# Performance work log

Measured on AMD Instinct MI355X. Metric: run time of the kernel, lower is better.

The kernel has to match this reference:

```python
"""Hybrid decoder layer: parallel stick-breaking attention and forgetting attention (FoX)
branches merged by per-channel sigmoid gates (Griffin-style), followed by a gated MLP
with a causal depthwise convolution (ConvFFN). 16 learned meta tokens are prepended
before the first layer and dropped from the output.

Inputs:  x (BATCH, SEQ, D_MODEL) float32 plus learned parameters.
Output:  (BATCH, SEQ, D_MODEL).
"""
import math
import jax, jax.numpy as jnp
from jax import lax
import numpy as np

D_MODEL = 1024
BATCH = 32
SEQ = 2048
DEPTH = 1

N_META = 16
BLOCK_Q = 128
HEAD_DIM = 64
H_SB = 8
H_FOX = 8
W_SB = H_SB * HEAD_DIM
W_FOX = H_FOX * HEAD_DIM
D_FF = ((8 * D_MODEL // 3 + 127) // 128) * 128
CONV_W = 3
RMS_EPS = 1e-6
IN_SIZES = (W_SB, W_SB, W_SB, W_FOX, W_FOX, W_FOX, H_FOX, D_MODEL, D_MODEL)
IN_COLS = 3 * W_SB + 3 * W_FOX + H_FOX + 2 * D_MODEL


def rmsnorm(x, g):
    xf = x.astype(jnp.float32)
    r = lax.rsqrt(jnp.mean(xf * xf, axis=-1, keepdims=True) + RMS_EPS)
    return (xf * r).astype(x.dtype) * g


def split_heads(t, n_heads):
    b, l, _ = t.shape
    return t.reshape(b, l, n_heads, HEAD_DIM).transpose(0, 2, 1, 3)


def merge_heads(t):
    b, h, l, d = t.shape
    return t.transpose(0, 2, 1, 3).reshape(b, l, h * d)


def query_blocks(total_len):
    bounds = [(0, min(N_META, total_len))]
    for s in range(N_META, total_len, BLOCK_Q):
        bounds.append((s, min(s + BLOCK_Q, total_len)))
    return bounds


def stick_breaking_block(q, k, v, start):
    tq, tk = q.shape[2], k.shape[2]
    z = jnp.einsum('bhqd,bhkd->bhqk', q, k).astype(jnp.float32) / math.sqrt(HEAD_DIM)
    t_idx = start + jnp.arange(tq)[:, None]
    s_idx = jnp.arange(tk)[None, :]
    strict = s_idx < t_idx
    log_beta = jax.nn.log_sigmoid(z)
    log_keep = jnp.where(strict, jax.nn.log_sigmoid(-z), 0.0)
    after = lax.cumsum(log_keep, axis=3, reverse=True) - log_keep
    w = jnp.where(strict, jnp.exp(log_beta + after), 0.0)
    return jnp.einsum('bhqk,bhkd->bhqd', w.astype(v.dtype), v)


def forgetting_block(q, k, v, cum_log_f, start):
    tq, tk = q.shape[2], k.shape[2]
    z = jnp.einsum('bhqd,bhkd->bhqk', q, k).astype(jnp.float32) / math.sqrt(HEAD_DIM)
    z = z + cum_log_f[:, :, start:start + tq, None] - cum_log_f[:, :, None, :tk]
    t_idx = start + jnp.arange(tq)[:, None]
    s_idx = jnp.arange(tk)[None, :]
    z = jnp.where(s_idx <= t_idx, z, -jnp.inf)
    p = jax.nn.softmax(z, axis=-1)
    return jnp.einsum('bhqk,bhkd->bhqd', p.astype(v.dtype), v)


def hybrid_mixer(h, w_in, b_forget, w_branch_sb, w_branch_fox, w_out):
    total_len = h.shape[1]
    proj = h @ w_in
    split_at = np.cumsum(IN_SIZES)[:-1].tolist()
    q_sb, k_sb, v_sb, q_fx, k_fx, v_fx, f_logit, g_sb, g_fx = jnp.split(proj, split_at, axis=-1)
    q_sb, k_sb, v_sb = split_heads(q_sb, H_SB), split_heads(k_sb, H_SB), split_heads(v_sb, H_SB)
    q_fx, k_fx, v_fx = split_heads(q_fx, H_FOX), split_heads(k_fx, H_FOX), split_heads(v_fx, H_FOX)
    log_f = jax.nn.log_sigmoid(f_logit.astype(jnp.float32) + b_forget.astype(jnp.float32))
    cum_log_f = jnp.cumsum(log_f, axis=1).transpose(0, 2, 1)

    out_sb, out_fx = [], []
    for start, end in query_blocks(total_len):
        out_sb.append(stick_breaking_block(q_sb[:, :, start:end], k_sb[:, :, :end], v_sb[:, :, :end], start))
        out_fx.append(forgetting_block(q_fx[:, :, start:end], k_fx[:, :, :end], v_fx[:, :, :end], cum_log_f, start))
    o_sb = merge_heads(jnp.concatenate(out_sb, axis=2))
    o_fx = merge_heads(jnp.concatenate(out_fx, axis=2))

    merged = jax.nn.sigmoid(g_sb) * (o_sb @ w_branch_sb) + jax.nn.sigmoid(g_fx) * (o_fx @ w_branch_fox)
    return merged @ w_out


def conv_ffn(h, w_up, conv_w, w_down):
    total_len = h.shape[1]
    u = h @ w_up
    u_pad = jnp.pad(u, ((0, 0), (CONV_W - 1, 0), (0, 0)))
    uc = sum(conv_w[j] * u_pad[:, j:j + total_len] for j in range(CONV_W))
    a, b = jnp.split(uc, 2, axis=-1)
    return (jax.nn.silu(a) * b) @ w_down


def setup_inputs(seed: int = 0) -> dict:
    key = jax.random.key(seed)
    ks = jax.random.split(key, 14)
    f32 = jnp.float32
    x = jax.random.normal(ks[0], (BATCH, SEQ, D_MODEL), f32)
    meta_tokens = jax.random.normal(ks[1], (N_META, D_MODEL), f32)
    norm_mix_g = 1.0 + 0.02 * jax.random.normal(ks[2], (DEPTH, D_MODEL), f32)
    w_in = jax.random.normal(ks[3], (DEPTH, D_MODEL, IN_COLS), f32) * D_MODEL ** -0.5
    b_forget = jnp.linspace(1.0, 6.0, H_FOX, dtype=f32)[None, :] + 0.1 * jax.random.normal(ks[4], (DEPTH, H_FOX), f32)
    w_branch_sb = jax.random.normal(ks[5], (DEPTH, W_SB, D_MODEL), f32) * W_SB ** -0.5
    w_branch_fox = jax.random.normal(ks[6], (DEPTH, W_FOX, D_MODEL), f32) * W_FOX ** -0.5
    w_out = jax.random.normal(ks[7], (DEPTH, D_MODEL, D_MODEL), f32) * D_MODEL ** -0.5
    norm_ffn_g = 1.0 + 0.02 * jax.random.normal(ks[8], (DEPTH, D_MODEL), f32)
    w_up = jax.random.normal(ks[9], (DEPTH, D_MODEL, 2 * D_FF), f32) * D_MODEL ** -0.5
    conv_w = jax.random.normal(ks[10], (DEPTH, CONV_W, 2 * D_FF), f32) * CONV_W ** -0.5
    w_down = jax.random.normal(ks[11], (DEPTH, D_FF, D_MODEL), f32) * D_FF ** -0.5
    norm_final_g = 1.0 + 0.02 * jax.random.normal(ks[12], (D_MODEL,), f32)
    return {"x": x, "meta_tokens": meta_tokens, "norm_mix_g": norm_mix_g, "w_in": w_in,
            "b_forget": b_forget, "w_branch_sb": w_branch_sb, "w_branch_fox": w_branch_fox,
            "w_out": w_out, "norm_ffn_g": norm_ffn_g, "w_up": w_up, "conv_w": conv_w,
            "w_down": w_down, "norm_final_g": norm_final_g}


def reference(x, meta_tokens, norm_mix_g, w_in, b_forget, w_branch_sb, w_branch_fox,
              w_out, norm_ffn_g, w_up, conv_w, w_down, norm_final_g):
    b = x.shape[0]
    meta = jnp.broadcast_to(meta_tokens[None].astype(x.dtype), (b, N_META, D_MODEL))
    h = jnp.concatenate([meta, x], axis=1)
    for layer in range(DEPTH):
        h = h + hybrid_mixer(rmsnorm(h, norm_mix_g[layer]), w_in[layer], b_forget[layer],
                             w_branch_sb[layer], w_branch_fox[layer], w_out[layer])
        h = h + conv_ffn(rmsnorm(h, norm_ffn_g[layer]), w_up[layer], conv_w[layer], w_down[layer])
    return rmsnorm(h, norm_final_g)[:, N_META:]
```

## Files before the change

kernel.hip:

```cpp
#include <hip/hip_runtime.h>
#include <hip/hip_cooperative_groups.h>
#include <cstdio>
#include <cstdint>
namespace cg = cooperative_groups;

#define LAS __attribute__((address_space(3)))
typedef unsigned short bf16_t;
typedef short bf16x8 __attribute__((ext_vector_type(8)));
typedef short s16x4 __attribute__((ext_vector_type(4)));
typedef float f32x2 __attribute__((ext_vector_type(2)));
typedef float f32x4 __attribute__((ext_vector_type(4)));
typedef float f32x16 __attribute__((ext_vector_type(16)));
typedef unsigned u32x2 __attribute__((ext_vector_type(2)));
typedef unsigned u32x4 __attribute__((ext_vector_type(4)));
typedef __bf16 bf16x2_t __attribute__((ext_vector_type(2)));

constexpr int NB = 32, SEQ = 2048, NMETA = 16, L = SEQ + NMETA, D = 1024, M = NB * L, DFF = 2816;
constexpr int NQKV = 3072, NGATE = 2048, NIN = 5120, INCOLS = 5128, NUP = 2 * DFF;
constexpr float EPS = 1e-6f, LOG2E = 1.4426950408889634f, C2 = 0.125f * LOG2E;
static_assert(M % 256 == 0, "M tiles");

constexpr size_t MiB = 1u << 20;
constexpr size_t WS_SS1 = 0, WS_SS2 = 512 * 1024, WS_FL = 1 * MiB, WS_CUM = 4 * MiB, WS_METAH = 7 * MiB;
constexpr size_t WS_WIN = 10 * MiB, WS_WBSB = 20 * MiB, WS_WBFX = 21 * MiB, WS_WOUT = 22 * MiB, WS_WUP = 24 * MiB, WS_WDN = 35 * MiB;
constexpr size_t WS_XN = 42 * MiB;
constexpr size_t WS_QKV = 172 * MiB;
constexpr size_t WS_G = 560 * MiB;
constexpr size_t WS_END = 818 * MiB;

__device__ __forceinline__ unsigned cvtpk(float lo, float hi) { f32x2 v = {lo, hi}; bf16x2_t b = __builtin_convertvector(v, bf16x2_t); return __builtin_bit_cast(unsigned, b); }
__device__ __forceinline__ float bflo(unsigned u) { return __uint_as_float(u << 16); }
__device__ __forceinline__ float bfhi(unsigned u) { return __uint_as_float(u & 0xffff0000u); }
__device__ __forceinline__ float sigmoid_(float x) { return __builtin_amdgcn_rcpf(1.f + __builtin_amdgcn_exp2f(-LOG2E * x)); }
__device__ __forceinline__ float wave_sum(float v) {
#pragma unroll
    for (int o = 1; o < 64; o <<= 1) v += __shfl_xor(v, o);
    return v;
}

namespace pg8 {
constexpr int BM = 256, BK = 64, HALF = 128, HTB = HALF * BK * 2, STAGE_BYTES = 8 * HTB, NXCD = 8, WGM = 8;
__host__ __device__ __forceinline__ int lds_byte(int r, int c) { const int st = (r >> 4) * 2 + (c >> 5), rr = r & 15, cc = c & 31, ob = rr * 64 + cc * 2; return st * 1024 + (ob ^ (((ob >> 9) & 1) << 5)); }
__host__ __device__ __forceinline__ void stage_rc(int b, int& R, int& C) { const int st = b / 1024, sb = b % 1024, swz = sb ^ (((sb >> 9) & 1) << 5); R = (st >> 1) * 16 + swz / 64; C = (st & 1) * 32 + (swz % 64) / 2; }
__host__ __device__ __forceinline__ int perm32(int rho) { const int n = rho >> 4, i = rho & 15; return 8 * (i >> 2) + 4 * n + (i & 3); }

struct Unit { int pm, pn; };
struct Gemm { const bf16_t* A; const bf16_t* Bt; int lda, K, mstep, moff; };

struct StaticOrder {
    int nM, nN, nwg, G, c;
    __device__ void init(int nM_, int nN_, int G_, int c_) { nM = nM_; nN = nN_; nwg = nM * nN; G = G_; c = c_; }
    __device__ bool next(int i, Unit& u) const {
        const long Lx = (long)i * G + c; if (Lx >= nwg) return false;
        int wgid = (int)Lx; { const int q = nwg / NXCD, r = nwg % NXCD, xcd = wgid % NXCD, off = wgid / NXCD; wgid = (xcd < r ? xcd * (q + 1) : r * (q + 1) + (xcd - r) * q) + off; }
        const int nig = WGM * nN, gid = wgid / nig, fm = gid * WGM, gsz = (nM - fm) < WGM ? (nM - fm) : WGM;
        u.pm = fm + ((wgid % nig) % gsz); u.pn = (wgid % nig) / gsz; return true;
    }
};

template <class Epi>
__device__ __forceinline__ void gemm_phase(LAS unsigned char* lds, const Gemm g, const StaticOrder& S, const Epi& E) {
    const int tid = threadIdx.x, wid = __builtin_amdgcn_readfirstlane(tid >> 6), lane = tid & 63, wr = wid >> 2, wc = wid & 3, fr = lane & 15, fq = lane >> 4;
    const int K = g.K, nt = K / BK, lda = g.lda;
    unsigned voffA[2], voffB[2];
#pragma unroll
    for (int i = 0; i < 2; ++i) { int R, C; stage_rc(tid * 16 + i * 8192, R, C); const int Rb = (R & ~31) + perm32(R & 31);
        voffA[i] = (unsigned)(R * lda + C) * 2u; voffB[i] = (unsigned)(Rb * K + C) * 2u; }
    const size_t kstep = (size_t)(BK * 2);
    const size_t hstA = (size_t)HALF * lda * 2, hstB = (size_t)HALF * K * 2;
    const unsigned ldsw = (unsigned)wid * 1024u;
    const int aoff = lds_byte(wr * 64 + fr, fq * 8), boff = lds_byte(wc * 32 + fr, fq * 8);
#define PG8_SA(b, h) (((b) * 2 + (h)) * HTB)
#define PG8_SB(b, h) ((4 + (b) * 2 + (h)) * HTB)
#define PG8_STAGE(bufoff, gbase, voff) do { _Pragma("unroll") for (int _i = 0; _i < 2; ++_i) \
        __builtin_amdgcn_global_load_lds((const unsigned*)((const char*)(gbase) + (voff)[_i]), (LAS unsigned*)(lds + (bufoff) + ldsw + _i * 8192), 16, 0, 0); } while (0)
#define PG8_LDA(dst, b, h) do { _Pragma("unroll") for (int m = 0; m < 4; ++m) _Pragma("unroll") for (int k = 0; k < 2; ++k) dst[m][k] = *(const LAS bf16x8*)(lds + PG8_SA(b, h) + aoff + m * 2048 + k * 1024); } while (0)
#define PG8_LDB(dst, b, h) do { _Pragma("unroll") for (int n = 0; n < 2; ++n) _Pragma("unroll") for (int k = 0; k < 2; ++k) dst[n][k] = *(const LAS bf16x8*)(lds + PG8_SB(b, h) + boff + n * 2048 + k * 1024); } while (0)
#define PG8_MMA(ai, bj, At, Bt) do { __builtin_amdgcn_s_setprio(1); _Pragma("unroll") for (int m = 0; m < 4; ++m) _Pragma("unroll") for (int n = 0; n < 2; ++n) _Pragma("unroll") for (int k = 0; k < 2; ++k) \
        acc[ai][bj][m][n] = __builtin_amdgcn_mfma_f32_16x16x32_bf16(Bt[n][k], At[m][k], acc[ai][bj][m][n], 0, 0, 0); __builtin_amdgcn_s_setprio(0); } while (0)
#define PG8_WAIT_V(n) asm volatile("s_waitcnt vmcnt(" #n ")" ::: "memory")
#define PG8_WAIT_L(n) asm volatile("s_waitcnt lgkmcnt(" #n ")" ::: "memory")
// ... 68 lines not shown
        const int col0 = wc * 32 + 8 * fq;
#pragma unroll
        for (int ai = 0; ai < 2; ++ai)
#pragma unroll
            for (int m = 0; m < 4; ++m) { bf16_t* rowp = base + (size_t)(row0 + ai * HALF + m * 16) * ldc + col0;
#pragma unroll
                for (int bj = 0; bj < 2; ++bj) { f32x4 v0 = acc[ai][bj][m][0], v1 = acc[ai][bj][m][1];
                    if (gate) {
#pragma unroll
                        for (int j = 0; j < 4; ++j) { v0[j] = sigmoid_(v0[j]); v1[j] = sigmoid_(v1[j]); } }
                    else { v0 = v0 * sc; v1 = v1 * sc; }
                    u32x4 w; w.x = cvtpk(v0[0], v0[1]); w.y = cvtpk(v0[2], v0[3]); w.z = cvtpk(v1[0], v1[1]); w.w = cvtpk(v1[2], v1[3]);
                    *(u32x4*)(rowp + bj * HALF) = w; } }
    }
};
template <int PASS> struct EpiBr {
    const bf16_t* G; bf16_t* MG;
    __device__ __forceinline__ void operator()(const Acc& acc, const Unit& u, int wr, int wc, int fr, int fq) const {
        const int row0 = u.pm * BM + wr * 64 + fr, col0 = u.pn * BM + wc * 32 + 8 * fq;
#pragma unroll
        for (int ai = 0; ai < 2; ++ai)
#pragma unroll
            for (int m = 0; m < 4; ++m) { const size_t row = (size_t)(row0 + ai * HALF + m * 16);
                const bf16_t* gp = G + row * NGATE + PASS * 1024 + col0; bf16_t* mp = MG + row * D + col0;
#pragma unroll
                for (int bj = 0; bj < 2; ++bj) { const u32x4 gv = *(const u32x4*)(gp + bj * HALF); f32x4 v0 = acc[ai][bj][m][0], v1 = acc[ai][bj][m][1];
                    v0[0] *= bflo(gv.x); v0[1] *= bfhi(gv.x); v0[2] *= bflo(gv.y); v0[3] *= bfhi(gv.y); v1[0] *= bflo(gv.z); v1[1] *= bfhi(gv.z); v1[2] *= bflo(gv.w); v1[3] *= bfhi(gv.w);
                    if (PASS == 1) { const u32x4 tv = *(const u32x4*)(mp + bj * HALF);
                        v0[0] += bflo(tv.x); v0[1] += bfhi(tv.x); v0[2] += bflo(tv.y); v0[3] += bfhi(tv.y); v1[0] += bflo(tv.z); v1[1] += bfhi(tv.z); v1[2] += bflo(tv.w); v1[3] += bfhi(tv.w); }
                    u32x4 w; w.x = cvtpk(v0[0], v0[1]); w.y = cvtpk(v0[2], v0[3]); w.z = cvtpk(v1[0], v1[1]); w.w = cvtpk(v1[2], v1[3]);
                    *(u32x4*)(mp + bj * HALF) = w; } }
    }
};
struct EpiOut {
    const float* x; const float* meta; float* out; float* metah; bf16_t* H1B; float* ss1;
    __device__ __forceinline__ void operator()(const Acc& acc, const Unit& u, int wr, int wc, int fr, int fq) const {
        const int row0 = u.pm * BM + wr * 64 + fr, col0 = u.pn * BM + wc * 32 + 8 * fq;
#pragma unroll
        for (int ai = 0; ai < 2; ++ai)
#pragma unroll
            for (int m = 0; m < 4; ++m) { const int row = row0 + ai * HALF + m * 16; const int b = row / L, t = row - b * L;
                const float* hs = (t < NMETA) ? meta + (size_t)t * D : x + ((size_t)b * SEQ + (t - NMETA)) * D;
                float* hd = (t < NMETA) ? metah + ((size_t)b * NMETA + t) * D : out + ((size_t)b * SEQ + (t - NMETA)) * D;
                float ss = 0.f;
#pragma unroll
                for (int bj = 0; bj < 2; ++bj) { const int c = col0 + bj * HALF;
                    const f32x4 h0 = *(const f32x4*)(hs + c), h1 = *(const f32x4*)(hs + c + 4);
                    const f32x4 v0 = acc[ai][bj][m][0] + h0, v1 = acc[ai][bj][m][1] + h1;
                    *(f32x4*)(hd + c) = v0; *(f32x4*)(hd + c + 4) = v1;
                    ss += (v0[0] * v0[0] + v0[1] * v0[1]) + (v0[2] * v0[2] + v0[3] * v0[3]) + (v1[0] * v1[0] + v1[1] * v1[1]) + (v1[2] * v1[2] + v1[3] * v1[3]);
                    u32x4 w; w.x = cvtpk(v0[0], v0[1]); w.y = cvtpk(v0[2], v0[3]); w.z = cvtpk(v1[0], v1[1]); w.w = cvtpk(v1[2], v1[3]);
                    *(u32x4*)(H1B + (size_t)row * D + c) = w; }
                ss += __shfl_xor(ss, 16); ss += __shfl_xor(ss, 32);
                if (fq == 0) atomicAdd(ss1 + row, ss); }
    }
};
__device__ __forceinline__ float fmac_ror1(float acc, float x, float c) { asm("s_nop 1\n\tv_fmac_f32_dpp %0, %1, %2 row_ror:1 row_mask:0xf bank_mask:0xf" : "+v"(acc) : "v"(x), "v"(c)); return acc; }
__device__ __forceinline__ float fmac_ror2(float acc, float x, float c) { asm("s_nop 1\n\tv_fmac_f32_dpp %0, %1, %2 row_ror:2 row_mask:0xf bank_mask:0xf" : "+v"(acc) : "v"(x), "v"(c)); return acc; }
struct EpiUp {
    const float* ss1; const float* convw; bf16_t* ACT; LAS float* halo;
    __device__ __forceinline__ void operator()(Acc& acc, const Unit& u, int wr, int wc, int fr, int fq) const {
        const int R0 = 254 * u.pm - 2;
        unsigned ok1 = 0, ok2 = 0, okst = 0;
#pragma unroll
        for (int ai = 0; ai < 2; ++ai)
#pragma unroll
            for (int m = 0; m < 4; ++m) { const int lr = ai * HALF + wr * 64 + m * 16 + fr, grow = R0 + lr; const bool inr = grow >= 0 && grow < M;
                const float r2 = inr ? __builtin_amdgcn_rsqf(ss1[inr ? grow : 0] * (1.f / D) + EPS) : 0.f;
                const int t = inr ? grow % L : 0;
                if (t >= 1) ok1 |= 1u << (ai * 4 + m); if (t >= 2) ok2 |= 1u << (ai * 4 + m); if (inr && lr >= 2) okst |= 1u << (ai * 4 + m);
#pragma unroll
                for (int bj = 0; bj < 2; ++bj)
#pragma unroll
                    for (int n = 0; n < 2; ++n) acc[ai][bj][m][n] = acc[ai][bj][m][n] * r2; }
        if (fr >= 14) {
#pragma unroll
            for (int ai = 0; ai < 2; ++ai)
#pragma unroll
                for (int bj = 0; bj < 2; ++bj)
#pragma unroll
                    for (int n = 0; n < 2; ++n) *(LAS f32x4*)(halo + ((ai * 2 + wr) * 2 + (fr - 14)) * 256 + bj * HALF + wc * 32 + 8 * fq + 4 * n) = acc[ai][bj][3][n];
        }
        asm volatile("s_waitcnt lgkmcnt(0)" ::: "memory"); __builtin_amdgcn_s_barrier(); asm volatile("" ::: "memory");
        const int chn = u.pn * 128 + wc * 32 + 8 * fq;
#pragma unroll
        for (int bj = 0; bj < 2; ++bj)
#pragma unroll
            for (int n = 0; n < 2; ++n) {
                asm volatile("" ::: "memory");
                const f32x4 c0 = *(const f32x4*)(convw + (size_t)0 * NUP + bj * DFF + chn + 4 * n), c1 = *(const f32x4*)(convw + (size_t)1 * NUP + bj * DFF + chn + 4 * n), c2 = *(const f32x4*)(convw + (size_t)2 * NUP + bj * DFF + chn + 4 * n);
#pragma unroll
                for (int ai = 0; ai < 2; ++ai) {
                    const int idx = ai * 2 + wr;
                    const f32x4 hreg = (idx > 0) ? *(const LAS f32x4*)(halo + ((idx - 1) * 2 + (fr == 15 ? 1 : 0)) * 256 + bj * HALF + wc * 32 + 8 * fq + 4 * n) : (f32x4){0.f, 0.f, 0.f, 0.f};
#pragma unroll
                    for (int m = 3; m >= 0; --m) {
                        const bool t1 = (ok1 >> (ai * 4 + m)) & 1u, t2 = (ok2 >> (ai * 4 + m)) & 1u;
                        const f32x4 cu = acc[ai][bj][m][n]; const f32x4 pv = (m > 0) ? acc[ai][bj][m > 0 ? m - 1 : 0][n] : hreg; f32x4 uc;
#pragma unroll
                        for (int j = 0; j < 4; ++j) { const float x1 = (fr == 15) ? pv[j] : cu[j], x2 = (fr >= 14) ? pv[j] : cu[j];
                            const float c1m = t1 ? c1[j] : 0.f, c0m = t2 ? c0[j] : 0.f;
                            uc[j] = fmac_ror2(fmac_ror1(c2[j] * cu[j], x1, c1m), x2, c0m); }
                        acc[ai][bj][m][n] = uc;
                    }
                }
                asm volatile("" ::: "memory"); __builtin_amdgcn_sched_barrier(0);
            }
#pragma unroll
        for (int ai = 0; ai < 2; ++ai)
#pragma unroll
            for (int m = 0; m < 4; ++m) {
                const f32x4 a0 = acc[ai][0][m][0], a1 = acc[ai][0][m][1], b0 = acc[ai][1][m][0], b1 = acc[ai][1][m][1];
                float v[8];
#pragma unroll
                for (int j = 0; j < 4; ++j) { v[j] = a0[j] * sigmoid_(a0[j]) * b0[j]; v[4 + j] = a1[j] * sigmoid_(a1[j]) * b1[j]; }
                if ((okst >> (ai * 4 + m)) & 1u) { u32x4 w; w.x = cvtpk(v[0], v[1]); w.y = cvtpk(v[2], v[3]); w.z = cvtpk(v[4], v[5]); w.w = cvtpk(v[6], v[7]);
                    const int grow = R0 + ai * HALF + wr * 64 + m * 16 + fr; *(u32x4*)(ACT + (size_t)grow * DFF + chn) = w; }
                __builtin_amdgcn_sched_barrier(0);
            }
    }
};
struct EpiDown {
    float* out; float* ss2;
    __device__ __forceinline__ void operator()(const Acc& acc, const Unit& u, int wr, int wc, int fr, int fq) const {
        const int row0 = u.pm * BM + wr * 64 + fr, col0 = u.pn * BM + wc * 32 + 8 * fq;
#pragma unroll
        for (int ai = 0; ai < 2; ++ai)
#pragma unroll
            for (int m = 0; m < 4; ++m) { const int row = row0 + ai * HALF + m * 16; const int b = row / L, t = row - b * L; const bool real = t >= NMETA;
                const int orow = b * SEQ + (real ? t - NMETA : 0); float* hd = out + (size_t)orow * D; float ss = 0.f;
                if (real) {
#pragma unroll
                    for (int bj = 0; bj < 2; ++bj) { const int c = col0 + bj * HALF;
                        const f32x4 h0 = *(const f32x4*)(hd + c), h1 = *(const f32x4*)(hd + c + 4);
                        const f32x4 v0 = acc[ai][bj][m][0] + h0, v1 = acc[ai][bj][m][1] + h1;
                        *(f32x4*)(hd + c) = v0; *(f32x4*)(hd + c + 4) = v1;
                        ss += (v0[0] * v0[0] + v0[1] * v0[1]) + (v0[2] * v0[2] + v0[3] * v0[3]) + (v1[0] * v1[0] + v1[1] * v1[1]) + (v1[2] * v1[2] + v1[3] * v1[3]); } }
                ss += __shfl_xor(ss, 16); ss += __shfl_xor(ss, 32);
                if (fq == 0 && real) atomicAdd(ss2 + orow, ss); }
    }
};
}

namespace att {
constexpr int SLOT = 16384, LDS_KB = 2 * SLOT;
__device__ __forceinline__ int crow(int r, int hi) { return (r & 3) + 8 * (r >> 2) + 4 * hi; }
__device__ __forceinline__ s16x4 vtr(const LAS unsigned char* p) { return __builtin_bit_cast(s16x4, __builtin_amdgcn_ds_read_tr16_b64_v4i16((LAS s16x4*)p)); }

template <bool FOX>
__device__ __forceinline__ void unit(bf16_t* QKV, const float* cum, int b, int h, int qt0, int nact, int NT, LAS unsigned char* lds) {
    const int tid = threadIdx.x, lane = tid & 63, r32 = lane & 31, hi = lane >> 5; const int wid = __builtin_amdgcn_readfirstlane(tid >> 6);
    const long rowbase = (long)b * L; const int colq = (FOX ? 1536 : 0) + h * 64, colk = colq + 512, colv = colq + 1024;
    const int tw0 = qt0 + 32 * wid, tq = tw0 + r32;
    LAS float* kbs = (LAS float*)(lds + LDS_KB);
    if (FOX) { for (int p = tid; p < 64 * NT; p += 512) { const int t = p - 48; kbs[p] = (t >= 0 && t < L) ? -cum[t] : 0.f; } }
    const int kkK = lane, kkV = 16 * (wid & 3) + (lane >> 2);
    const bf16_t* kcol = QKV + colk + wid * 8; const bf16_t* vcol = QKV + colv + (wid >> 2) * 32 + (lane & 3) * 8;
#define ATT_ISSUE(i, slot) do { const int tk_ = 64 * (i) - 48; int ta_ = tk_ + kkK; ta_ = ta_ < 0 ? 0 : ta_; int tb_ = tk_ + kkV; tb_ = tb_ < 0 ? 0 : tb_; \
        __builtin_amdgcn_global_load_lds((const unsigned*)(kcol + (rowbase + ta_) * NQKV), (LAS unsigned*)(lds + (slot) * SLOT + wid * 1024), 16, 0, 0); \
        __builtin_amdgcn_global_load_lds((const unsigned*)(vcol + (rowbase + tb_) * NQKV), (LAS unsigned*)(lds + (slot) * SLOT + 8192 + wid * 1024), 16, 0, 0); } while (0)
    ATT_ISSUE(FOX ? 0 : NT - 1, 0);
    bf16x8 qr[4];
    { const int tqc = tq < 0 ? 0 : tq; const bf16_t* qp = QKV + (rowbase + tqc) * NQKV + colq + hi * 8;
#pragma unroll
      for (int d0 = 0; d0 < 4; ++d0) qr[d0] = *(const bf16x8*)(qp + d0 * 16); }
    f32x16 o[2]; o[0] = f32x16{}; o[1] = f32x16{};
    float mref = 0.f, lsum = 0.f, carry = 0.f;
    const float him = hi == 0 ? 1.f : 0.f;
    asm volatile("s_waitcnt vmcnt(0) lgkmcnt(0)\n\ts_barrier" ::: "memory");
    for (int s = 0; s < NT; ++s) {
        const int i = FOX ? s : NT - 1 - s;
        if (s + 1 < NT) ATT_ISSUE(FOX ? s + 1 : NT - 2 - s, (s + 1) & 1);
        const int tk0 = 64 * i - 48;
        const bool skip = FOX ? (tk0 > tw0 + 31) : (tk0 >= tw0 + 31);
        if (wid < nact && !skip) {
            const LAS unsigned char* Ks = lds + (s & 1) * SLOT; const LAS unsigned char* Vs = Ks + 8192;
            const bool needmask = (i == 0) || (tk0 + 63 >= tw0);
            f32x16 p0, p1;
            if (FOX) {
#pragma unroll
                for (int g = 0; g < 4; ++g) { const f32x4 a = *(const LAS f32x4*)(kbs + 64 * i + 4 * hi + 8 * g), c = *(const LAS f32x4*)(kbs + 64 * i + 32 + 4 * hi + 8 * g);
#pragma unroll
                    for (int j = 0; j < 4; ++j) { p0[4 * g + j] = a[j] - mref; p1[4 * g + j] = c[j] - mref; } }
            } else { p0 = f32x16{}; p1 = f32x16{}; }
            const LAS unsigned char* kp = Ks + hi * 1024 + r32 * 16;
#pragma unroll
            for (int d0 = 0; d0 < 4; ++d0) { const bf16x8 a0 = *(const LAS bf16x8*)(kp + d0 * 2048), a1 = *(const LAS bf16x8*)(kp + d0 * 2048 + 512);
                p0 = __builtin_amdgcn_mfma_f32_32x32x16_bf16(a0, qr[d0], p0, 0, 0, 0); p1 = __builtin_amdgcn_mfma_f32_32x32x16_bf16(a1, qr[d0], p1, 0, 0, 0); }
            if (FOX) {
                if (needmask) {
#pragma unroll
                    for (int r = 0; r < 16; ++r) { const int tk = tk0 + crow(r, hi); if (!(tk >= 0 && tk <= tq)) p0[r] = -1e30f; if (!(tk + 32 >= 0 && tk + 32 <= tq)) p1[r] = -1e30f; } }
                float rm = p0[0];
#pragma unroll
                for (int r = 1; r < 16; ++r) rm = __builtin_fmaxf(rm, p0[r]);
#pragma unroll
                for (int r = 0; r < 16; ++r) rm = __builtin_fmaxf(rm, p1[r]);
                { auto rr = __builtin_amdgcn_permlane32_swap(__float_as_uint(rm), __float_as_uint(rm), false, false); rm = __builtin_fmaxf(__uint_as_float(rr[0]), __uint_as_float(rr[1])); }
                if (s == 0 || __any(rm > 8.f)) {
                    const float dl = (s == 0) ? rm : __builtin_fmaxf(rm, 0.f); mref += dl;
                    const float f = __builtin_amdgcn_exp2f(-dl); lsum *= f;
#pragma unroll
                    for (int r = 0; r < 16; ++r) { p0[r] -= dl; p1[r] -= dl; o[0][r] *= f; o[1][r] *= f; } }
                float sacc = 0.f;
#pragma unroll
                for (int r = 0; r < 16; ++r) { p0[r] = __builtin_amdgcn_exp2f(p0[r]); p1[r] = __builtin_amdgcn_exp2f(p1[r]); sacc += p0[r] + p1[r]; }
                lsum += sacc;
            } else {
                f32x16 s0, s1;
#pragma unroll
                for (int r = 0; r < 16; ++r) { const float z0 = __builtin_fminf(p0[r], 80.f), z1 = __builtin_fminf(p1[r], 80.f);
                    s0[r] = __builtin_amdgcn_logf(1.f + __builtin_amdgcn_exp2f(z0)); s1[r] = __builtin_amdgcn_logf(1.f + __builtin_amdgcn_exp2f(z1));
                    p0[r] = z0 - s0[r]; p1[r] = z1 - s1[r]; }
                if (needmask) {
#pragma unroll
                    for (int r = 0; r < 16; ++r) { const int tk = tk0 + crow(r, hi); const bool v0 = tk >= 0 && tk < tq, v1 = tk + 32 >= 0 && tk + 32 < tq;
                        s0[r] = v0 ? s0[r] : 0.f; p0[r] = v0 ? p0[r] : -1e30f; s1[r] = v1 ? s1[r] : 0.f; p1[r] = v1 ? p1[r] : -1e30f; } }
                float run = carry;
#pragma unroll
                for (int hf = 1; hf >= 0; --hf)
#pragma unroll
                    for (int g = 3; g >= 0; --g) {
                        f32x16& sp = hf ? s1 : s0; f32x16& pp = hf ? p1 : p0;
                        const float a2 = sp[4 * g + 3], a1 = a2 + sp[4 * g + 2], a0 = a1 + sp[4 * g + 1], G = a0 + sp[4 * g];
                        auto rr = __builtin_amdgcn_permlane32_swap(__float_as_uint(G), __float_as_uint(G), false, false);
                        const float base = run + him * __uint_as_float(rr[1]);
                        pp[4 * g + 3] = __builtin_amdgcn_exp2f(pp[4 * g + 3] - base); pp[4 * g + 2] = __builtin_amdgcn_exp2f(pp[4 * g + 2] - (base + a2));
                        pp[4 * g + 1] = __builtin_amdgcn_exp2f(pp[4 * g + 1] - (base + a1)); pp[4 * g] = __builtin_amdgcn_exp2f(pp[4 * g] - (base + a0));
                        run += __uint_as_float(rr[0]) + __uint_as_float(rr[1]);
                    }
                carry = run;
            }
            u32x4 pw[4];
#pragma unroll
            for (int k = 0; k < 2; ++k) { pw[k] = (u32x4){cvtpk(p0[8 * k], p0[8 * k + 1]), cvtpk(p0[8 * k + 2], p0[8 * k + 3]), cvtpk(p0[8 * k + 4], p0[8 * k + 5]), cvtpk(p0[8 * k + 6], p0[8 * k + 7])};
                pw[2 + k] = (u32x4){cvtpk(p1[8 * k], p1[8 * k + 1]), cvtpk(p1[8 * k + 2], p1[8 * k + 3]), cvtpk(p1[8 * k + 4], p1[8 * k + 5]), cvtpk(p1[8 * k + 6], p1[8 * k + 7])}; }
            const LAS unsigned char* vp = Vs + ((lane >> 4) & 1) * 32 + (lane & 3) * 8 + (4 * hi + ((lane & 15) >> 2)) * 64;
#pragma unroll
            for (int dh = 0; dh < 2; ++dh)
#pragma unroll
                for (int kg = 0; kg < 4; ++kg) { const s16x4 lo = vtr(vp + dh * 4096 + kg * 1024), hh = vtr(vp + dh * 4096 + kg * 1024 + 512);
                    const bf16x8 vf = (bf16x8){lo[0], lo[1], lo[2], lo[3], hh[0], hh[1], hh[2], hh[3]};
                    o[dh] = __builtin_amdgcn_mfma_f32_32x32x16_bf16(vf, __builtin_bit_cast(bf16x8, pw[kg]), o[dh], 0, 0, 0); }
        }
        asm volatile("s_waitcnt vmcnt(0) lgkmcnt(0)\n\ts_barrier" ::: "memory");
    }
#undef ATT_ISSUE
    if (wid < nact) {
        float inv = 1.f;
        if (FOX) { auto rr = __builtin_amdgcn_permlane32_swap(__float_as_uint(lsum), __float_as_uint(lsum), false, false); inv = 1.f / (__uint_as_float(rr[0]) + __uint_as_float(rr[1])); }
        if (tq >= 0) { bf16_t* op = QKV + (rowbase + tq) * NQKV + colq + 4 * hi;
#pragma unroll
            for (int dh = 0; dh < 2; ++dh)
#pragma unroll
                for (int g = 0; g < 4; ++g) { u32x2 w; w.x = cvtpk(o[dh][4 * g] * inv, o[dh][4 * g + 1] * inv); w.y = cvtpk(o[dh][4 * g + 2] * inv, o[dh][4 * g + 3] * inv);
                    *(u32x2*)(op + 32 * dh + 8 * g) = w; } }
    }
}
}

__device__ __forceinline__ void transpose_item(const float* W, int ldw, int K, bf16_t* WT, int k0, int dst0, int src0, const float* kscale, LAS float* scr, int lane) {
#pragma unroll 8
    for (int i = 0; i < 32; ++i) { const int kk = 2 * i + (lane >> 5); float v = W[(size_t)(k0 + kk) * ldw + src0 + (lane & 31)]; if (kscale) v *= kscale[k0 + kk]; scr[kk * 33 + (lane & 31)] = v; }
    asm volatile("s_waitcnt lgkmcnt(0)" ::: "memory");
    const int c = lane & 7;
#pragma unroll
    for (int j = 0; j < 4; ++j) { const int n = (lane >> 3) + 8 * j; const LAS float* s = scr + (8 * c) * 33 + n;
        u32x4 o; o.x = cvtpk(s[0 * 33], s[1 * 33]); o.y = cvtpk(s[2 * 33], s[3 * 33]); o.z = cvtpk(s[4 * 33], s[5 * 33]); o.w = cvtpk(s[6 * 33], s[7 * 33]);
        *(u32x4*)(WT + (size_t)(dst0 + n) * K + k0 + 8 * c) = o; }
    asm volatile("s_waitcnt lgkmcnt(0)" ::: "memory");
}

struct Args { const float *x, *meta, *g1, *w_in, *bf, *wbsb, *wbfx, *wout, *g2, *wup, *convw, *wdown, *gf; float* out; unsigned char* ws; };

constexpr int LDS_BYTES = 147456;
__global__ void __launch_bounds__(512, 2) fwd_mega(Args a) {
    extern __shared__ __attribute__((aligned(16))) unsigned char lds_[];
    LAS unsigned char* lds = (LAS unsigned char*)lds_;
    cg::grid_group grid = cg::this_grid();
    const int tid = threadIdx.x, lane = tid & 63, wave = __builtin_amdgcn_readfirstlane(tid >> 6);
    const int G = gridDim.x, bx = blockIdx.x;
    const int gw = bx * 8 + wave, NGW = G * 8;
    unsigned char* ws = a.ws;
    float* ss1 = (float*)(ws + WS_SS1); float* ss2 = (float*)(ws + WS_SS2); float* fl = (float*)(ws + WS_FL); float* cum = (float*)(ws + WS_CUM); float* metah = (float*)(ws + WS_METAH);
    bf16_t* Win_t = (bf16_t*)(ws + WS_WIN); bf16_t* Wbsb_t = (bf16_t*)(ws + WS_WBSB); bf16_t* Wbfx_t = (bf16_t*)(ws + WS_WBFX); bf16_t* Wout_t = (bf16_t*)(ws + WS_WOUT);
    bf16_t* Wup_t = (bf16_t*)(ws + WS_WUP); bf16_t* Wdn_t = (bf16_t*)(ws + WS_WDN);
    bf16_t* XN = (bf16_t*)(ws + WS_XN); bf16_t* QKV = (bf16_t*)(ws + WS_QKV); bf16_t* GT = (bf16_t*)(ws + WS_G); bf16_t* H1B = GT; bf16_t* ACT = QKV; bf16_t* MG = XN;

    {
        LAS float* scr = (LAS float*)(lds + wave * 8704);
        LAS float* wfl = (LAS float*)(lds + 69632);
        for (int idx = tid; idx < 8192; idx += 512) { const int k = idx >> 3, j = idx & 7; wfl[j * 1024 + k] = a.w_in[(size_t)k * INCOLS + NQKV + j]; }
        for (int i = bx * 512 + tid; i < M; i += G * 512) { ss1[i] = 0.f; if (i < NB * SEQ) ss2[i] = 0.f; }
        constexpr int I_IN = 16 * 160, I_BR = 8 * 32, I_OUT = 16 * 32, I_UP = 16 * 176, I_DN = 44 * 32;
        constexpr int NITEMS = I_IN + 2 * I_BR + I_OUT + I_UP + I_DN;
        for (int it = gw; it < NITEMS; it += NGW) {
            int r = it;
            if (r < I_IN) { const int kb = r / 160, nb = r % 160, d0 = 32 * nb; transpose_item(a.w_in, INCOLS, D, Win_t, 64 * kb, d0, d0 < NQKV ? d0 : d0 + 8, nullptr, scr, lane); continue; } r -= I_IN;
            if (r < I_BR) { const int kb = r / 32, nb = r % 32; transpose_item(a.wbsb, D, 512, Wbsb_t, 64 * kb, 32 * nb, 32 * nb, nullptr, scr, lane); continue; } r -= I_BR;
            if (r < I_BR) { const int kb = r / 32, nb = r % 32; transpose_item(a.wbfx, D, 512, Wbfx_t, 64 * kb, 32 * nb, 32 * nb, nullptr, scr, lane); continue; } r -= I_BR;
            if (r < I_OUT) { const int kb = r / 32, nb = r % 32; transpose_item(a.wout, D, D, Wout_t, 64 * kb, 32 * nb, 32 * nb, nullptr, scr, lane); continue; } r -= I_OUT;
            if (r < I_UP) { const int kb = r / 176, nb = r % 176, d0 = 32 * nb, pn = d0 >> 8, bj = (d0 >> 7) & 1, j = d0 & 127;
                transpose_item(a.wup, NUP, D, Wup_t, 64 * kb, d0, bj * DFF + 128 * pn + j, a.g2, scr, lane); continue; } r -= I_UP;
            { const int kb = r / 32, nb = r % 32; transpose_item(a.wdown, D, DFF, Wdn_t, 64 * kb, 32 * nb, 32 * nb, nullptr, scr, lane); }
        }
        __syncthreads();
        f32x4 gv[4];
#pragma unroll
        for (int j = 0; j < 4; ++j) gv[j] = ((const f32x4*)a.g1)[lane + 64 * j];
        for (int m = gw; m < M; m += NGW) {
            const int b = m / L, t = m - b * L;
            const f32x4* xr = (const f32x4*)((t < NMETA) ? a.meta + (size_t)t * D : a.x + ((size_t)b * SEQ + (t - NMETA)) * D) + lane;
            f32x4 v[4]; float s = 0.f;
#pragma unroll
            for (int j = 0; j < 4; ++j) { v[j] = xr[64 * j]; s += (v[j].x * v[j].x + v[j].y * v[j].y) + (v[j].z * v[j].z + v[j].w * v[j].w); }
            const float r = __builtin_amdgcn_rsqf(wave_sum(s) * (1.f / D) + EPS);
#pragma unroll
            for (int j = 0; j < 4; ++j) v[j] = v[j] * r * gv[j];
            u32x2* o8 = (u32x2*)(XN + (size_t)m * D) + lane;
#pragma unroll
            for (int j = 0; j < 4; ++j) { u32x2 w; w.x = cvtpk(v[j].x, v[j].y); w.y = cvtpk(v[j].z, v[j].w); o8[64 * j] = w; }
            float mine = 0.f;
#pragma unroll
            for (int jj = 0; jj < 8; ++jj) { float d = 0.f;
#pragma unroll
                for (int j = 0; j < 4; ++j) { const f32x4 w = *(const LAS f32x4*)(wfl + jj * 1024 + 4 * (lane + 64 * j)); d += (v[j].x * w.x + v[j].y * w.y) + (v[j].z * w.z + v[j].w * w.w); }
                d = wave_sum(d); if (lane == jj) mine = d; }
            if (lane < 8) fl[(size_t)m * 8 + lane] = mine;
        }
    }
    grid.sync();

    {
        pg8::Gemm g{XN, Win_t, D, D, 256, 0}; pg8::StaticOrder S; S.init(M / 256, NIN / 256, G, bx);
        pg8::EpiIn E{QKV, GT};
        pg8::gemm_phase<pg8::EpiIn>(lds, g, S, E);
        if (wave == 0) for (int seq = bx; seq < NB * 8; seq += G) { const int b = seq >> 3, h = seq & 7; const float bias = a.bf[h]; float carry = 0.f;
            for (int c = 0; c < (L + 63) / 64; ++c) { const int t = 64 * c + lane; float v = 0.f;
                if (t < L) { const float xx = fl[((size_t)b * L + t) * 8 + h] + bias; v = __builtin_fminf(xx, 0.f) * LOG2E - __builtin_amdgcn_logf(1.f + __builtin_amdgcn_exp2f(-__builtin_fabsf(xx) * LOG2E)); }
#pragma unroll
                for (int o = 1; o < 64; o <<= 1) { const float n = __shfl_up(v, o); if (lane >= o) v += n; }
                if (t < L) cum[(size_t)seq * L + t] = carry + v;
                carry += __shfl(v, 63); } }
    }
    grid.sync();

    for (int bh = bx; bh < NB * 8; bh += G) {
        const int b = bh >> 3, h = bh & 7;
        for (int jj = 0; jj < 9; ++jj) { const int j = 7 - jj; const bool mt = j < 0; att::unit<false>(QKV, nullptr, b, h, mt ? -16 : NMETA + 256 * j, mt ? 1 : 8, mt ? 1 : 4 * j + 5, lds); }
        for (int jj = 0; jj < 9; ++jj) { const int j = 7 - jj; const bool mt = j < 0; att::unit<true>(QKV, cum + (size_t)bh * L, b, h, mt ? -16 : NMETA + 256 * j, mt ? 1 : 8, mt ? 1 : 4 * j + 5, lds); }
    }
    grid.sync();

    {
        pg8::StaticOrder S; S.init(M / 256, D / 256, G, bx);
        { pg8::Gemm g{QKV, Wbsb_t, NQKV, 512, 256, 0}; pg8::EpiBr<0> E{GT, MG}; pg8::gemm_phase<pg8::EpiBr<0>>(lds, g, S, E); }
        { pg8::Gemm g{QKV + 1536, Wbfx_t, NQKV, 512, 256, 0}; pg8::EpiBr<1> E{GT, MG}; pg8::gemm_phase<pg8::EpiBr<1>>(lds, g, S, E); }
    }
    grid.sync();

    {
        pg8::Gemm g{MG, Wout_t, D, D, 256, 0}; pg8::StaticOrder S; S.init(M / 256, D / 256, G, bx);
        pg8::EpiOut E{a.x, a.meta, a.out, metah, H1B, ss1};
        pg8::gemm_phase<pg8::EpiOut>(lds, g, S, E);
    }
    grid.sync();

    {
        pg8::Gemm g{H1B, Wup_t, D, D, 254, -2}; pg8::StaticOrder S; S.init(261, NUP / 256, G, bx);
        pg8::EpiUp E{ss1, a.convw, ACT, (LAS float*)(lds + pg8::STAGE_BYTES)};
        pg8::gemm_phase<pg8::EpiUp>(lds, g, S, E);
    }
    grid.sync();

    {
        pg8::Gemm g{ACT, Wdn_t, DFF, DFF, 256, 0}; pg8::StaticOrder S; S.init(M / 256, D / 256, G, bx);
        pg8::EpiDown E{a.out, ss2};
        pg8::gemm_phase<pg8::EpiDown>(lds, g, S, E);
    }
    grid.sync();

    {
        f32x4 gv[4];
#pragma unroll
        for (int j = 0; j < 4; ++j) gv[j] = ((const f32x4*)a.gf)[lane + 64 * j];
        for (int m = gw; m < NB * SEQ; m += NGW) {
            const float r = __builtin_amdgcn_rsqf(ss2[m] * (1.f / D) + EPS);
            f32x4* p = (f32x4*)(a.out + (size_t)m * D) + lane;
#pragma unroll
            for (int j = 0; j < 4; ++j) p[64 * j] = p[64 * j] * r * gv[j];
        }
    }
}

extern "C" void kernel_launch(void* const* d_in, const int* in_sizes, int n_in, void* d_out, int out_size, void* d_ws, size_t ws_size, hipStream_t stream) {
    static int grid = 0;
    if (grid == 0) {
        if (n_in != 13 || out_size != NB * SEQ * D || ws_size < WS_END) { fprintf(stderr, "kernel_launch: unexpected shapes (n_in %d out %d ws %zu)\n", n_in, out_size, ws_size); grid = -1; return; }
        int dev = 0, cus = 0, per_cu = 0;
        (void)hipGetDevice(&dev);
        (void)hipDeviceGetAttribute(&cus, hipDeviceAttributeMultiprocessorCount, dev);
        (void)hipFuncSetAttribute((const void*)fwd_mega, hipFuncAttributeMaxDynamicSharedMemorySize, LDS_BYTES);
        (void)hipOccupancyMaxActiveBlocksPerMultiprocessor(&per_cu, (const void*)fwd_mega, 512, LDS_BYTES);
        if (per_cu < 1) per_cu = 1;
        grid = cus * per_cu;
    }
    if (grid < 0) return;
    Args a{};
    a.x = (const float*)d_in[0]; a.meta = (const float*)d_in[1]; a.g1 = (const float*)d_in[2]; a.w_in = (const float*)d_in[3]; a.bf = (const float*)d_in[4];
    a.wbsb = (const float*)d_in[5]; a.wbfx = (const float*)d_in[6]; a.wout = (const float*)d_in[7]; a.g2 = (const float*)d_in[8]; a.wup = (const float*)d_in[9];
    a.convw = (const float*)d_in[10]; a.wdown = (const float*)d_in[11]; a.gf = (const float*)d_in[12]; a.out = (float*)d_out; a.ws = (unsigned char*)d_ws;
    void* args[] = {&a};
    hipError_t e = hipLaunchCooperativeKernel((const void*)fwd_mega, dim3(grid), dim3(512), args, LDS_BYTES, stream);
    if (e != hipSuccess) fprintf(stderr, "cooperative launch failed: %s (grid %d)\n", hipGetErrorString(e), grid);
}
```

Measured before the change: 3.437 ms.

## Replace grid.sync with XCD-hierarchical barrier and skip meta rows in down GEMM

```diff
diff --git a/kernel.hip b/kernel.hip
--- a/kernel.hip
+++ b/kernel.hip
@@ -21,12 +21,14 @@
 static_assert(M % 256 == 0, "M tiles");
 
 constexpr size_t MiB = 1u << 20;
+constexpr size_t WS_BAR = 800 * 1024, WS_BAR_BYTES = 16384;
 constexpr size_t WS_SS1 = 0, WS_SS2 = 512 * 1024, WS_FL = 1 * MiB, WS_CUM = 4 * MiB, WS_METAH = 7 * MiB;
 constexpr size_t WS_WIN = 10 * MiB, WS_WBSB = 20 * MiB, WS_WBFX = 21 * MiB, WS_WOUT = 22 * MiB, WS_WUP = 24 * MiB, WS_WDN = 35 * MiB;
 constexpr size_t WS_XN = 42 * MiB;
 constexpr size_t WS_QKV = 172 * MiB;
 constexpr size_t WS_G = 560 * MiB;
-constexpr size_t WS_END = 818 * MiB;
+constexpr size_t WS_O = 820 * MiB;
+constexpr size_t WS_END = 950 * MiB;
 
 __device__ __forceinline__ unsigned cvtpk(float lo, float hi) { f32x2 v = {lo, hi}; bf16x2_t b = __builtin_convertvector(v, bf16x2_t); return __builtin_bit_cast(unsigned, b); }
 __device__ __forceinline__ float bflo(unsigned u) { return __uint_as_float(u << 16); }
@@ -201,7 +203,7 @@
                     u32x4 w; w.x = cvtpk(v0[0], v0[1]); w.y = cvtpk(v0[2], v0[3]); w.z = cvtpk(v1[0], v1[1]); w.w = cvtpk(v1[2], v1[3]);
                     *(u32x4*)(H1B + (size_t)row * D + c) = w; }
                 ss += __shfl_xor(ss, 16); ss += __shfl_xor(ss, 32);
-                if (fq == 0) atomicAdd(ss1 + row, ss); }
+                if (fq == 0) unsafeAtomicAdd(ss1 + row, ss); }
     }
 };
 __device__ __forceinline__ float fmac_ror1(float acc, float x, float c) { asm("s_nop 1\n\tv_fmac_f32_dpp %0, %1, %2 row_ror:1 row_mask:0xf bank_mask:0xf" : "+v"(acc) : "v"(x), "v"(c)); return acc; }
@@ -217,7 +219,7 @@
             for (int m = 0; m < 4; ++m) { const int lr = ai * HALF + wr * 64 + m * 16 + fr, grow = R0 + lr; const bool inr = grow >= 0 && grow < M;
                 const float r2 = inr ? __builtin_amdgcn_rsqf(ss1[inr ? grow : 0] * (1.f / D) + EPS) : 0.f;
                 const int t = inr ? grow % L : 0;
-                if (t >= 1) ok1 |= 1u << (ai * 4 + m); if (t >= 2) ok2 |= 1u << (ai * 4 + m); if (inr && lr >= 2) okst |= 1u << (ai * 4 + m);
+                if (t >= 1) ok1 |= 1u << (ai * 4 + m); if (t >= 2) ok2 |= 1u << (ai * 4 + m); if (inr && lr >= 2 && t >= NMETA) okst |= 1u << (ai * 4 + m);
 #pragma unroll
                 for (int bj = 0; bj < 2; ++bj)
 #pragma unroll
@@ -264,7 +266,7 @@
 #pragma unroll
                 for (int j = 0; j < 4; ++j) { v[j] = a0[j] * sigmoid_(a0[j]) * b0[j]; v[4 + j] = a1[j] * sigmoid_(a1[j]) * b1[j]; }
                 if ((okst >> (ai * 4 + m)) & 1u) { u32x4 w; w.x = cvtpk(v[0], v[1]); w.y = cvtpk(v[2], v[3]); w.z = cvtpk(v[4], v[5]); w.w = cvtpk(v[6], v[7]);
-                    const int grow = R0 + ai * HALF + wr * 64 + m * 16 + fr; *(u32x4*)(ACT + (size_t)grow * DFF + chn) = w; }
+                    const int grow = R0 + ai * HALF + wr * 64 + m * 16 + fr, bb = grow / L, arow = grow - bb * L - NMETA + bb * SEQ; *(u32x4*)(ACT + (size_t)arow * DFF + chn) = w; }
                 __builtin_amdgcn_sched_barrier(0);
             }
     }
@@ -276,17 +278,15 @@
 #pragma unroll
         for (int ai = 0; ai < 2; ++ai)
 #pragma unroll
-            for (int m = 0; m < 4; ++m) { const int row = row0 + ai * HALF + m * 16; const int b = row / L, t = row - b * L; const bool real = t >= NMETA;
-                const int orow = b * SEQ + (real ? t - NMETA : 0); float* hd = out + (size_t)orow * D; float ss = 0.f;
-                if (real) {
-#pragma unroll
-                    for (int bj = 0; bj < 2; ++bj) { const int c = col0 + bj * HALF;
-                        const f32x4 h0 = *(const f32x4*)(hd + c), h1 = *(const f32x4*)(hd + c + 4);
-                        const f32x4 v0 = acc[ai][bj][m][0] + h0, v1 = acc[ai][bj][m][1] + h1;
-                        *(f32x4*)(hd + c) = v0; *(f32x4*)(hd + c + 4) = v1;
-                        ss += (v0[0] * v0[0] + v0[1] * v0[1]) + (v0[2] * v0[2] + v0[3] * v0[3]) + (v1[0] * v1[0] + v1[1] * v1[1]) + (v1[2] * v1[2] + v1[3] * v1[3]); } }
+            for (int m = 0; m < 4; ++m) { const int row = row0 + ai * HALF + m * 16; float* hd = out + (size_t)row * D; float ss = 0.f;
+#pragma unroll
+                for (int bj = 0; bj < 2; ++bj) { const int c = col0 + bj * HALF;
+                    const f32x4 h0 = *(const f32x4*)(hd + c), h1 = *(const f32x4*)(hd + c + 4);
+                    const f32x4 v0 = acc[ai][bj][m][0] + h0, v1 = acc[ai][bj][m][1] + h1;
+                    *(f32x4*)(hd + c) = v0; *(f32x4*)(hd + c + 4) = v1;
+                    ss += (v0[0] * v0[0] + v0[1] * v0[1]) + (v0[2] * v0[2] + v0[3] * v0[3]) + (v1[0] * v1[0] + v1[1] * v1[1]) + (v1[2] * v1[2] + v1[3] * v1[3]); }
                 ss += __shfl_xor(ss, 16); ss += __shfl_xor(ss, 32);
-                if (fq == 0 && real) atomicAdd(ss2 + orow, ss); }
+                if (fq == 0) unsafeAtomicAdd(ss2 + row, ss); }
     }
 };
 }
@@ -297,7 +297,7 @@
 __device__ __forceinline__ s16x4 vtr(const LAS unsigned char* p) { return __builtin_bit_cast(s16x4, __builtin_amdgcn_ds_read_tr16_b64_v4i16((LAS s16x4*)p)); }
 
 template <bool FOX>
-__device__ __forceinline__ void unit(bf16_t* QKV, const float* cum, int b, int h, int qt0, int nact, int NT, LAS unsigned char* lds) {
+__device__ __forceinline__ void unit(const bf16_t* QKV, bf16_t* O, const float* cum, int b, int h, int qt0, int nact, int NT, LAS unsigned char* lds) {
     const int tid = threadIdx.x, lane = tid & 63, r32 = lane & 31, hi = lane >> 5; const int wid = __builtin_amdgcn_readfirstlane(tid >> 6);
     const long rowbase = (long)b * L; const int colq = (FOX ? 1536 : 0) + h * 64, colk = colq + 512, colv = colq + 1024;
     const int tw0 = qt0 + 32 * wid, tq = tw0 + r32;
@@ -398,7 +398,7 @@
     if (wid < nact) {
         float inv = 1.f;
         if (FOX) { auto rr = __builtin_amdgcn_permlane32_swap(__float_as_uint(lsum), __float_as_uint(lsum), false, false); inv = 1.f / (__uint_as_float(rr[0]) + __uint_as_float(rr[1])); }
-        if (tq >= 0) { bf16_t* op = QKV + (rowbase + tq) * NQKV + colq + 4 * hi;
+        if (tq >= 0) { bf16_t* op = O + (rowbase + tq) * D + (FOX ? 512 : 0) + h * 64 + 4 * hi;
 #pragma unroll
             for (int dh = 0; dh < 2; ++dh)
 #pragma unroll
@@ -406,6 +406,67 @@
                     *(u32x2*)(op + 32 * dh + 8 * g) = w; } }
     }
 }
+}
+
+#define XB_TMO      128
+#define XB_XCNT(j)  (256  + 64 * (j))
+#define XB_XSUB(j)  (1280 + 64 * (j))
+#define XB_XGEN(j)  (2304 + 64 * (j))
+#define XB_TOP      3328
+#define XB_TOPGEN   3392
+#define XCD_BAR_WORDS 3456
+#define XB_SPIN_CAP (1u << 18)
+__device__ __forceinline__ unsigned xb_ld(unsigned* p)              { return __hip_atomic_load(p, __ATOMIC_RELAXED, __HIP_MEMORY_SCOPE_AGENT); }
+__device__ __forceinline__ unsigned xb_add(unsigned* p, unsigned v) { return __hip_atomic_fetch_add(p, v, __ATOMIC_RELAXED, __HIP_MEMORY_SCOPE_AGENT); }
+__device__ __forceinline__ unsigned xb_xcc_id() { return (unsigned)__builtin_amdgcn_s_getreg((3 << 11) | 20) & 0xFu; }
+#define XB_SPIN(cond, bar) do { unsigned _sp = 0; while (cond) { __builtin_amdgcn_s_sleep(1); \
+    if ((++_sp & 255u) == 0u) { if (xb_ld(&(bar)[XB_TMO])) break; if (_sp > XB_SPIN_CAP) { atomicAdd(&(bar)[XB_TMO], 1u); break; } } } } while (0)
+struct XcdBarrier { unsigned* bar; unsigned x; volatile LAS unsigned* st; };
+__device__ __forceinline__ XcdBarrier xcd_barrier_post(unsigned* bar, volatile LAS unsigned* st) {
+    XcdBarrier b; b.bar = bar; b.x = xb_xcc_id(); b.st = st;
+    if (threadIdx.x == 0) (void)xb_add(&bar[XB_XCNT(b.x)], 1u);
+    return b;
+}
+__device__ __forceinline__ void xcd_barrier_complete(unsigned* bar, unsigned x, unsigned& nloc, unsigned& nx) {
+    const unsigned G = gridDim.x * gridDim.y * gridDim.z;
+    unsigned sum, cnt, mine, sp = 0u;
+    for (;;) {
+        sum = 0u; cnt = 0u; mine = 0u;
+#pragma unroll
+        for (unsigned j = 0; j < 16; ++j) { const unsigned c = xb_ld(&bar[XB_XCNT(j)]); sum += c; cnt += (c > 0u) ? 1u : 0u; mine = (j == x) ? c : mine; }
+        if (sum == G) break;
+        __builtin_amdgcn_s_sleep(1);
+        if ((++sp & 255u) == 0u) { if (xb_ld(&bar[XB_TMO])) break; if (sp > XB_SPIN_CAP) { atomicAdd(&bar[XB_TMO], 1u); break; } }
+    }
+    nloc = mine > 0u ? mine : 1u; nx = cnt > 0u ? cnt : 1u;
+}
+__device__ __forceinline__ void xcd_barrier(const XcdBarrier& b) {
+    asm volatile("s_waitcnt vmcnt(0)" ::: "memory");
+    __syncthreads();
+    if (threadIdx.x == 0) {
+        unsigned* bar = b.bar;
+        __builtin_amdgcn_s_waitcnt(0);
+        unsigned nloc = b.st[0], nx = b.st[1];
+        if (nloc == 0u) { xcd_barrier_complete(bar, b.x, nloc, nx); b.st[0] = nloc; b.st[1] = nx; }
+        const unsigned old = xb_add(&bar[XB_XSUB(b.x)], 1u);
+        const unsigned gen = old / nloc;
+        if (old + 1u == (gen + 1u) * nloc) {
+            __builtin_amdgcn_fence(__ATOMIC_RELEASE, "agent");
+            asm volatile("s_waitcnt vmcnt(0)" ::: "memory");
+            const unsigned og = xb_add(&bar[XB_TOP], 1u);
+            const unsigned tg = og / nx;
+            if (og + 1u == (tg + 1u) * nx) xb_add(&bar[XB_TOPGEN], 1u);
+            else XB_SPIN(xb_ld(&bar[XB_TOPGEN]) == tg, bar);
+            __builtin_amdgcn_fence(__ATOMIC_ACQUIRE, "agent");
+            xb_add(&bar[XB_XGEN(b.x)], 1u);
+            asm volatile("s_waitcnt vmcnt(0)" ::: "memory");
+        } else {
+            XB_SPIN(xb_ld(&bar[XB_XGEN(b.x)]) == gen, bar);
+            __builtin_amdgcn_fence(__ATOMIC_ACQUIRE, "agent");
+            asm volatile("s_waitcnt vmcnt(0)" ::: "memory");
+        }
+    }
+    __syncthreads();
 }
 
 __device__ __forceinline__ void transpose_item(const float* W, int ldw, int K, bf16_t* WT, int k0, int dst0, int src0, const float* kscale, LAS float* scr, int lane) {
@@ -431,10 +492,14 @@
     const int G = gridDim.x, bx = blockIdx.x;
     const int gw = bx * 8 + wave, NGW = G * 8;
     unsigned char* ws = a.ws;
+    volatile LAS unsigned* misc = (volatile LAS unsigned*)(lds + LDS_BYTES - 64);
+    if (tid < 16) misc[tid] = 0u;
+    __syncthreads();
+    const XcdBarrier xbar = xcd_barrier_post((unsigned*)(ws + WS_BAR), misc);
     float* ss1 = (float*)(ws + WS_SS1); float* ss2 = (float*)(ws + WS_SS2); float* fl = (float*)(ws + WS_FL); float* cum = (float*)(ws + WS_CUM); float* metah = (float*)(ws + WS_METAH);
     bf16_t* Win_t = (bf16_t*)(ws + WS_WIN); bf16_t* Wbsb_t = (bf16_t*)(ws + WS_WBSB); bf16_t* Wbfx_t = (bf16_t*)(ws + WS_WBFX); bf16_t* Wout_t = (bf16_t*)(ws + WS_WOUT);
     bf16_t* Wup_t = (bf16_t*)(ws + WS_WUP); bf16_t* Wdn_t = (bf16_t*)(ws + WS_WDN);
-    bf16_t* XN = (bf16_t*)(ws + WS_XN); bf16_t* QKV = (bf16_t*)(ws + WS_QKV); bf16_t* GT = (bf16_t*)(ws + WS_G); bf16_t* H1B = GT; bf16_t* ACT = QKV; bf16_t* MG = XN;
+    bf16_t* XN = (bf16_t*)(ws + WS_XN); bf16_t* QKV = (bf16_t*)(ws + WS_QKV); bf16_t* GT = (bf16_t*)(ws + WS_G); bf16_t* H1B = GT; bf16_t* ACT = QKV; bf16_t* MG = XN; bf16_t* OB = (bf16_t*)(ws + WS_O);
 
     {
         LAS float* scr = (LAS float*)(lds + wave * 8704);
@@ -492,42 +557,46 @@
                 if (t < L) cum[(size_t)seq * L + t] = carry + v;
                 carry += __shfl(v, 63); } }
     }
-    grid.sync();
-
+    xcd_barrier(xbar);
+
+#ifndef ATT_REPEAT
+#define ATT_REPEAT 1
+#endif
+    for (int rep = 0; rep < ATT_REPEAT; ++rep)
     for (int bh = bx; bh < NB * 8; bh += G) {
         const int b = bh >> 3, h = bh & 7;
-        for (int jj = 0; jj < 9; ++jj) { const int j = 7 - jj; const bool mt = j < 0; att::unit<false>(QKV, nullptr, b, h, mt ? -16 : NMETA + 256 * j, mt ? 1 : 8, mt ? 1 : 4 * j + 5, lds); }
-        for (int jj = 0; jj < 9; ++jj) { const int j = 7 - jj; const bool mt = j < 0; att::unit<true>(QKV, cum + (size_t)bh * L, b, h, mt ? -16 : NMETA + 256 * j, mt ? 1 : 8, mt ? 1 : 4 * j + 5, lds); }
-    }
-    grid.sync();
+        for (int jj = 0; jj < 9; ++jj) { const int j = 7 - jj; const bool mt = j < 0; att::unit<false>(QKV, OB, nullptr, b, h, mt ? -16 : NMETA + 256 * j, mt ? 1 : 8, mt ? 1 : 4 * j + 5, lds); }
+        for (int jj = 0; jj < 9; ++jj) { const int j = 7 - jj; const bool mt = j < 0; att::unit<true>(QKV, OB, cum + (size_t)bh * L, b, h, mt ? -16 : NMETA + 256 * j, mt ? 1 : 8, mt ? 1 : 4 * j + 5, lds); }
+    }
+    xcd_barrier(xbar);
 
     {
         pg8::StaticOrder S; S.init(M / 256, D / 256, G, bx);
-        { pg8::Gemm g{QKV, Wbsb_t, NQKV, 512, 256, 0}; pg8::EpiBr<0> E{GT, MG}; pg8::gemm_phase<pg8::EpiBr<0>>(lds, g, S, E); }
-        { pg8::Gemm g{QKV + 1536, Wbfx_t, NQKV, 512, 256, 0}; pg8::EpiBr<1> E{GT, MG}; pg8::gemm_phase<pg8::EpiBr<1>>(lds, g, S, E); }
-    }
-    grid.sync();
+        { pg8::Gemm g{OB, Wbsb_t, D, 512, 256, 0}; pg8::EpiBr<0> E{GT, MG}; pg8::gemm_phase<pg8::EpiBr<0>>(lds, g, S, E); }
+        { pg8::Gemm g{OB + 512, Wbfx_t, D, 512, 256, 0}; pg8::EpiBr<1> E{GT, MG}; pg8::gemm_phase<pg8::EpiBr<1>>(lds, g, S, E); }
+    }
+    xcd_barrier(xbar);
 
     {
         pg8::Gemm g{MG, Wout_t, D, D, 256, 0}; pg8::StaticOrder S; S.init(M / 256, D / 256, G, bx);
         pg8::EpiOut E{a.x, a.meta, a.out, metah, H1B, ss1};
         pg8::gemm_phase<pg8::EpiOut>(lds, g, S, E);
     }
-    grid.sync();
+    xcd_barrier(xbar);
 
     {
         pg8::Gemm g{H1B, Wup_t, D, D, 254, -2}; pg8::StaticOrder S; S.init(261, NUP / 256, G, bx);
         pg8::EpiUp E{ss1, a.convw, ACT, (LAS float*)(lds + pg8::STAGE_BYTES)};
         pg8::gemm_phase<pg8::EpiUp>(lds, g, S, E);
     }
-    grid.sync();
+    xcd_barrier(xbar);
 
     {
-        pg8::Gemm g{ACT, Wdn_t, DFF, DFF, 256, 0}; pg8::StaticOrder S; S.init(M / 256, D / 256, G, bx);
+        pg8::Gemm g{ACT, Wdn_t, DFF, DFF, 256, 0}; pg8::StaticOrder S; S.init(NB * SEQ / 256, D / 256, G, bx);
         pg8::EpiDown E{a.out, ss2};
         pg8::gemm_phase<pg8::EpiDown>(lds, g, S, E);
     }
-    grid.sync();
+    xcd_barrier(xbar);
 
     {
         f32x4 gv[4];
@@ -559,6 +628,7 @@
     a.x = (const float*)d_in[0]; a.meta = (const float*)d_in[1]; a.g1 = (const float*)d_in[2]; a.w_in = (const float*)d_in[3]; a.bf = (const float*)d_in[4];
     a.wbsb = (const float*)d_in[5]; a.wbfx = (const float*)d_in[6]; a.wout = (const float*)d_in[7]; a.g2 = (const float*)d_in[8]; a.wup = (const float*)d_in[9];
     a.convw = (const float*)d_in[10]; a.wdown = (const float*)d_in[11]; a.gf = (const float*)d_in[12]; a.out = (float*)d_out; a.ws = (unsigned char*)d_ws;
+    (void)hipMemsetAsync((char*)d_ws + WS_BAR, 0, WS_BAR_BYTES, stream);
     void* args[] = {&a};
     hipError_t e = hipLaunchCooperativeKernel((const void*)fwd_mega, dim3(grid), dim3(512), args, LDS_BYTES, stream);
     if (e != hipSuccess) fprintf(stderr, "cooperative launch failed: %s (grid %d)\n", hipGetErrorString(e), grid);
```

New measurement: 3.279 ms. 4.6% less time.
